# Kernel optimization log

Measured on AMD Instinct MI355X. Metric: run time of the kernel, lower is better.

## Reference

```python
import math
import jax, jax.numpy as jnp
from jax import lax
import numpy as np

D_MODEL = 2048
BATCH = 1
SEQ = 8192
DEPTH = 2
DEC_BATCH = 16
DEC_SEQ = 2048

PLE_DIM = 256
GRID_W = 64
QBLK = 128
N_BRANCH = 4
H_A = 4
DK_A = 64
DV_A = 128
H_B = 4
Q_RANK_B = 512
KV_RANK_B = 512
DN_B = 128
DR_B = 64
DV_B = 128
H_C = 4
KV_C = 2
DH_C = 128
H_D = 4
DH_D = 128
DILATIONS = ((128, 1), (512, 4), (2048, 16))
N_DIL = 3
BRANCH_W = 512
D_FF = 4 * D_MODEL
N_BUCKETS = 32
REL_MAX_DIST = 1024
N_BIAS_HEADS = H_A + N_DIL * H_D
ROPE_THETA = 10000.0
NORM_EPS = 1e-6
NEG_INF = -1e30
IN_SIZES = (H_A * 2 * DK_A, H_A * 2 * DK_A, H_A * DV_A,
            Q_RANK_B, KV_RANK_B, DR_B,
            H_C * DH_C, KV_C * DH_C, KV_C * DH_C,
            N_DIL * H_D * DH_D, H_D * DH_D, H_D * DH_D)
IN_SPLITS = tuple(int(s) for s in np.cumsum(IN_SIZES)[:-1])
IN_WIDTH = int(sum(IN_SIZES))


def rms_norm(x, g):
    xf = x.astype(jnp.float32)
    y = xf * lax.rsqrt(jnp.mean(xf * xf, axis=-1, keepdims=True) + NORM_EPS)
    return (y * g).astype(x.dtype)


def rel_bucket(rel):
    half = N_BUCKETS // 2
    exact = half // 2
    n = jnp.abs(rel)
    nf = jnp.maximum(n, 1).astype(jnp.float32)
    large = exact + (jnp.log(nf / exact) / math.log(REL_MAX_DIST / exact) * (half - exact)).astype(jnp.int32)
    large = jnp.minimum(large, half - 1)
    return jnp.where(rel > 0, half, 0) + jnp.where(n < exact, n, large)


def rope(x, pos):
    d = x.shape[-1]
    half = d // 2
    inv = jnp.power(ROPE_THETA, -2.0 * jnp.arange(half, dtype=jnp.float32) / d)
    ang = pos[:, None] * inv[None, :]
    cos = jnp.cos(ang)[:, None, :]
    sin = jnp.sin(ang)[:, None, :]
    x1 = x[..., :half].astype(jnp.float32)
    x2 = x[..., half:].astype(jnp.float32)
    return jnp.concatenate([x1 * cos - x2 * sin, x2 * cos + x1 * sin], axis=-1).astype(x.dtype)


def axial_rope(x, row, col):
    half = x.shape[-1] // 2
    return jnp.concatenate([rope(x[..., :half], row), rope(x[..., half:], col)], axis=-1)


def dense_attention(q, k, v, bias_tbl, scale):
    B, S, Hk, G, dk = q.shape
    T = k.shape[1]
    nb = S // QBLK
    qb = q.reshape(B, nb, QBLK, Hk, G, dk).transpose(1, 0, 2, 3, 4, 5)
    kpos = jnp.arange(T, dtype=jnp.int32)

    def one(args):
        qblk, idx = args
        s = jnp.einsum('bqhgd,bkhd->bhgqk', qblk, k, preferred_element_type=jnp.float32) * scale
        if bias_tbl is not None:
            qpos = idx * QBLK + jnp.arange(QBLK, dtype=jnp.int32)
            bucket = rel_bucket(kpos[None, :] - qpos[:, None])
            s = s + bias_tbl[bucket].transpose(2, 3, 0, 1)
        p = jax.nn.softmax(s, axis=-1)
        return jnp.einsum('bhgqk,bkhd->bqhgd', p.astype(v.dtype), v)

    o = lax.map(one, (qb, jnp.arange(nb, dtype=jnp.int32)))
    return o.transpose(1, 0, 2, 3, 4, 5).reshape(B, S, Hk, G, v.shape[-1])


def dilated_band_attention(q, k, v, window, dil, bias_tbl, scale):
    B, S, H, d = q.shape
    half = window // (2 * dil)
    L = S // dil
    nb = -(-L // half)
    Lp = nb * half

    def to_sub(x):
        return x.reshape(B, L, dil, H, x.shape[-1]).transpose(0, 2, 1, 3, 4)

    qs = jnp.pad(to_sub(q), ((0, 0), (0, 0), (0, Lp - L), (0, 0), (0, 0))).reshape(B, dil, nb, half, H, d)

    def key_blocks(x):
        xp = jnp.pad(to_sub(x), ((0, 0), (0, 0), (half, Lp - L + half), (0, 0), (0, 0)))
        xb = xp.reshape(B, dil, nb + 2, half, H, x.shape[-1])
        return jnp.concatenate([xb[:, :, :-2], xb[:, :, 1:-1], xb[:, :, 2:]], axis=3)

    kb = key_blocks(k)
    vb = key_blocks(v)
    s = jnp.einsum('brnqhd,brnkhd->brnhqk', qs, kb, preferred_element_type=jnp.float32) * scale
    qi = jnp.arange(half, dtype=jnp.int32)[:, None]
    kj = jnp.arange(3 * half, dtype=jnp.int32)[None, :]
    rel = kj - half - qi
    bias = bias_tbl[rel_bucket(rel * dil)].transpose(2, 0, 1)
    kpos = (jnp.arange(nb, dtype=jnp.int32)[:, None] - 1) * half + kj
    valid = (kpos >= 0) & (kpos < L)
    mask = (jnp.abs(rel) <= half)[None] & valid[:, None, :]
    s = jnp.where(mask[:, None], s + bias, NEG_INF)
    lse = jax.nn.logsumexp(s, axis=-1)
    p = jnp.exp(s - lse[..., None])
    o = jnp.einsum('brnhqk,brnkhd->brnqhd', p.astype(v.dtype), vb)
    o = o.reshape(B, dil, Lp, H, d)[:, :, :L].transpose(0, 2, 1, 3, 4).reshape(B, S, H, d)
    lse = lse.transpose(0, 1, 2, 4, 3).reshape(B, dil, Lp, H)[:, :, :L].transpose(0, 2, 1, 3).reshape(B, S, H)
    return o, lse


def diff_attention(aq, ak, av, q_g, k_g, lq1, lk1, lq2, lk2, out_g, bias_tbl, lam_init):
    B, S, _ = aq.shape
    q = rms_norm(aq.reshape(B, S, H_A, 2, DK_A), q_g)
    k = rms_norm(ak.reshape(B, S, H_A, 2, DK_A), k_g)
    v = av.reshape(B, S, H_A, DV_A)
    tbl = bias_tbl[:, :, None]
    o1 = dense_attention(q[:, :, :, 0, None], k[:, :, :, 0], v, tbl, DK_A ** -0.5)
    o2 = dense_attention(q[:, :, :, 1, None], k[:, :, :, 1], v, tbl, DK_A ** -0.5)
    lam = (jnp.exp(jnp.sum(lq1.astype(jnp.float32) * lk1.astype(jnp.float32)))
           - jnp.exp(jnp.sum(lq2.astype(jnp.float32) * lk2.astype(jnp.float32))) + lam_init)
    o = (o1 - lam.astype(o1.dtype) * o2)[:, :, :, 0]
    o = rms_norm(o, out_g) * (1.0 - lam_init)
    return o.reshape(B, S, H_A * DV_A)


def latent_attention(cq, ckv, kr, cq_g, ckv_g, w_uq, w_ukv, q_g, k_g, pos):
    B, S, _ = cq.shape
    q = (rms_norm(cq, cq_g) @ w_uq).reshape(B, S, H_B, DN_B + DR_B)
    kv = (rms_norm(ckv, ckv_g) @ w_ukv).reshape(B, S, H_B, DN_B + DV_B)
    k_nope = kv[..., :DN_B]
    v = kv[..., DN_B:]
    k = jnp.concatenate([k_nope, jnp.broadcast_to(kr[:, :, None, :], (B, S, H_B, DR_B))], axis=-1)
    q = rms_norm(q, q_g)
    k = rms_norm(k, k_g)
    q = jnp.concatenate([q[..., :DN_B], rope(q[..., DN_B:], pos)], axis=-1)
    k = jnp.concatenate([k[..., :DN_B], rope(k[..., DN_B:], pos)], axis=-1)
    o = dense_attention(q[:, :, :, None], k, v, None, (DN_B + DR_B) ** -0.5)
    return o.reshape(B, S, H_B * DV_B)


def axial_gqa(cq, ck, cv, q_g, k_g, row, col):
    B, S, _ = cq.shape
    q = axial_rope(rms_norm(cq.reshape(B, S, H_C, DH_C), q_g), row, col)
    k = axial_rope(rms_norm(ck.reshape(B, S, KV_C, DH_C), k_g), row, col)
    v = cv.reshape(B, S, KV_C, DH_C)
    o = dense_attention(q.reshape(B, S, KV_C, H_C // KV_C, DH_C), k, v, None, DH_C ** -0.5)
    return o.reshape(B, S, H_C * DH_C)


def dilated_mixture(dq, dk, dv, q_g, k_g, bias_tbl):
    B, S, _ = dq.shape
    q = rms_norm(dq.reshape(B, S, N_DIL, H_D, DH_D), q_g)
    k = rms_norm(dk.reshape(B, S, H_D, DH_D), k_g)
    v = dv.reshape(B, S, H_D, DH_D)
    outs = []
    lses = []
    for g, (window, dil) in enumerate(DILATIONS):
        o, l = dilated_band_attention(q[:, :, g], k, v, window, dil,
                                      bias_tbl[:, g * H_D:(g + 1) * H_D], DH_D ** -0.5)
        outs.append(o)
        lses.append(l)
    w = jax.nn.softmax(jnp.stack(lses), axis=0)
    o = jnp.einsum('gbsh,gbshd->bshd', w.astype(v.dtype), jnp.stack(outs))
    return o.reshape(B, S, H_D * DH_D)


def setup_inputs(seed: int = 0) -> dict:
    key = jax.random.key(seed)
    ks = iter(jax.random.split(key, 40))
    f32 = jnp.float32

    def nrm(shape, scale):
        return jax.random.normal(next(ks), shape, f32) * scale

    def gain(shape):
        return 1.0 + 0.1 * jax.random.normal(next(ks), shape, f32)

    return {
        'x_prompt': nrm((BATCH, SEQ, D_MODEL), 1.0),
        'x_sample': nrm((DEC_BATCH, DEC_SEQ, D_MODEL), 1.0),
        'p_prompt': nrm((DEPTH, BATCH, SEQ, PLE_DIM), 1.0),
        'p_sample': nrm((DEPTH, DEC_BATCH, DEC_SEQ, PLE_DIM), 1.0),
        'rel_bias': nrm((N_BUCKETS, N_BIAS_HEADS), 0.5),
        'norm_mix': gain((DEPTH, D_MODEL)),
        'w_in': nrm((DEPTH, D_MODEL, IN_WIDTH), D_MODEL ** -0.5),
        'a_q_norm': gain((DEPTH, DK_A)),
        'a_k_norm': gain((DEPTH, DK_A)),
        'a_lambda_q1': nrm((DEPTH, DK_A), 0.1),
        'a_lambda_k1': nrm((DEPTH, DK_A), 0.1),
        'a_lambda_q2': nrm((DEPTH, DK_A), 0.1),
        'a_lambda_k2': nrm((DEPTH, DK_A), 0.1),
        'a_out_norm': gain((DEPTH, DV_A)),
        'b_cq_norm': gain((DEPTH, Q_RANK_B)),
        'b_ckv_norm': gain((DEPTH, KV_RANK_B)),
        'b_w_uq': nrm((DEPTH, Q_RANK_B, H_B * (DN_B + DR_B)), Q_RANK_B ** -0.5),
        'b_w_ukv': nrm((DEPTH, KV_RANK_B, H_B * (DN_B + DV_B)), KV_RANK_B ** -0.5),
        'b_q_norm': gain((DEPTH, DN_B + DR_B)),
        'b_k_norm': gain((DEPTH, DN_B + DR_B)),
        'c_q_norm': gain((DEPTH, DH_C)),
        'c_k_norm': gain((DEPTH, DH_C)),
        'd_q_norm': gain((DEPTH, DH_D)),
        'd_k_norm': gain((DEPTH, DH_D)),
        'w_gate': nrm((DEPTH, N_BRANCH, D_MODEL, D_MODEL), D_MODEL ** -0.5),
        'w_branch': nrm((DEPTH, N_BRANCH, BRANCH_W, D_MODEL), BRANCH_W ** -0.5),
        'w_out': nrm((DEPTH, D_MODEL, D_MODEL), D_MODEL ** -0.5),
        'norm_ffn': gain((DEPTH, D_MODEL)),
        'w_ff1': nrm((DEPTH, D_MODEL, D_FF), D_MODEL ** -0.5),
        'w_ff2': nrm((DEPTH, D_FF, D_MODEL), D_FF ** -0.5),
        'norm_ple': gain((DEPTH, D_MODEL)),
        'w_ple_gate': nrm((DEPTH, D_MODEL, D_MODEL), D_MODEL ** -0.5),
        'w_ple_proj': nrm((DEPTH, PLE_DIM, D_MODEL), PLE_DIM ** -0.5),
    }


def reference(x_prompt, x_sample, p_prompt, p_sample, rel_bias, norm_mix, w_in,
# ... rest of the reference not shown
```

## Files before the change

kernel.hip:

```cpp
#include <hip/hip_runtime.h>
#include <hip/hip_cooperative_groups.h>
#include <cstdio>
#include <cstdint>
namespace cg = cooperative_groups;

#ifndef COOP
#define COOP 1
#endif
#ifndef ATTN_V2
#define ATTN_V2 1
#endif

#define LAS __attribute__((address_space(3)))
typedef unsigned short bf16_t;
typedef short bf16x8 __attribute__((ext_vector_type(8)));
typedef float f32x4 __attribute__((ext_vector_type(4)));
typedef float f32x16 __attribute__((ext_vector_type(16)));
typedef unsigned u32x4 __attribute__((ext_vector_type(4)));
typedef unsigned u32x2 __attribute__((ext_vector_type(2)));
typedef float f32x4u __attribute__((ext_vector_type(4), aligned(4)));

constexpr int DM = 2048, TALL = 40960, TP = 8192, SS = 2048;
constexpr int NP = 5120;
constexpr int TCM = 24576;
// ... 4 lines not shown
constexpr float EPS = 1e-6f;
constexpr int TABA_N = 16384, TABA_OFF = 8192, TABD_N = 2304, TABD_OFF = 1152;

constexpr size_t MiB = 1u << 20;
constexpr size_t WS_CTL = 0;
constexpr size_t WS_TABA = 64 * 1024;
constexpr size_t WS_TABD = 384 * 1024;
constexpr size_t WS_SS = 512 * 1024;
constexpr size_t WS_W = 1 * MiB;
constexpr size_t WO_IN = 0;
constexpr size_t WO_INV = WO_IN + (size_t)NP * 2048 * 2;
constexpr size_t WO_G = WO_INV + (size_t)NVT * 2048 * 2;
constexpr size_t WO_B = WO_G + (size_t)8192 * 2048 * 2;
constexpr size_t WO_O = WO_B + (size_t)8192 * 512 * 2;
constexpr size_t WO_1 = WO_O + (size_t)2048 * 2048 * 2;
constexpr size_t WO_2 = WO_1 + (size_t)8192 * 2048 * 2;
constexpr size_t WO_PG = WO_2 + (size_t)2048 * 8192 * 2;
constexpr size_t WO_PP = WO_PG + (size_t)2048 * 2048 * 2;
constexpr size_t WO_UQ = WO_PP + (size_t)2048 * 256 * 2;
constexpr size_t WO_UKN = WO_UQ + (size_t)768 * 512 * 2;
constexpr size_t WO_UKV = WO_UKN + (size_t)512 * 512 * 2;
constexpr size_t WO_END = WO_UKV + (size_t)512 * 512 * 2;
static_assert(WO_END <= 148 * MiB, "weights");
constexpr size_t WS_H = WS_W + 148 * MiB;
constexpr size_t WS_R1 = WS_H + (size_t)TCM * 2048 * 2;
constexpr size_t R1_PROJ = 0;
constexpr size_t R1_VT = R1_PROJ + (size_t)TCM * NP * 2;
constexpr size_t R1_QB = R1_VT + (size_t)NVT * TCM * 2;
constexpr size_t R1_KB = R1_QB + (size_t)TCM * 768 * 2;
constexpr size_t R1_VTB = R1_KB + (size_t)TCM * 768 * 2;
constexpr size_t R1_END = R1_VTB + (size_t)512 * TCM * 2;
static_assert(R1_END >= (size_t)TCM * 8192 * 2, "Y / FFH overlay");
constexpr size_t WS_R2 = WS_R1 + R1_END;
constexpr size_t WS_R3 = WS_R2 + (size_t)TCM * 2048 * 4;
constexpr size_t WS_END = WS_R3 + (size_t)TCM * 2048 * 2;

constexpr int LDS_BYTES = 147456;

typedef float f32x2_t __attribute__((ext_vector_type(2))); typedef __bf16 bf16x2_t __attribute__((ext_vector_type(2)));
__device__ __forceinline__ unsigned cvt_pk_bf16(float lo, float hi) { f32x2_t v = {lo, hi}; bf16x2_t b = __builtin_convertvector(v, bf16x2_t); return __builtin_bit_cast(unsigned, b); }
__device__ __forceinline__ float bf_lo(unsigned u) { return __uint_as_float(u << 16); }
__device__ __forceinline__ float bf_hi(unsigned u) { return __uint_as_float(u & 0xffff0000u); }
__device__ __forceinline__ float wave_sum(float v) {
#pragma unroll
    for (int o = 1; o < 64; o <<= 1) v += __shfl_xor(v, o);
    return v;
}
__device__ __forceinline__ float sigmoidf_fast(float x) { return __builtin_amdgcn_rcpf(1.0f + __builtin_amdgcn_exp2f(-x * LOG2E)); }
__device__ __forceinline__ const float* xrow_ptr(const float* s0, const float* s1, int m) { return m < TP ? s0 + (size_t)m * DM : s1 + (size_t)(m - TP) * DM; }

namespace pg8 {
constexpr int BM = 256, BK = 64, HALF = 128, HTB = HALF * BK * 2, STAGE_BYTES = 8 * HTB, NXCD = 8, WGM = 8;
__host__ __device__ __forceinline__ int lds_byte(int r, int c) { const int st = (r >> 4) * 2 + (c >> 5), rr = r & 15, cc = c & 31, ob = rr * 64 + cc * 2; return st * 1024 + (ob ^ (((ob >> 9) & 1) << 5)); }
__host__ __device__ __forceinline__ void stage_rc(int b, int& R, int& C) { const int st = b / 1024, sb = b % 1024, swz = sb ^ (((sb >> 9) & 1) << 5); R = (st >> 1) * 16 + swz / 64; C = (st & 1) * 32 + (swz % 64) / 2; }
__host__ __device__ __forceinline__ int perm32(int rho) { const int n = rho >> 4, i = rho & 15; return 8 * (i >> 2) + 4 * n + (i & 3); }

struct Unit { int pm, pn; long aoff; };
struct Gemm { const bf16_t* A; const bf16_t* Bt; int lda, ldb, K; };

struct Order {
    int nM, nN, nwg, G, c, rep, adiv; long astep;
    __device__ void init(int nM_, int nN_, int G_, int c_, int rep_, int adiv_, long astep_) { nM = nM_; nN = nN_; nwg = nM * nN; G = G_; c = c_; rep = rep_; adiv = adiv_; astep = astep_; }
    __device__ bool next(int i, Unit& u) const {
        const int t = i / rep, sub = i - t * rep;
        const long L = (long)t * G + c; if (L >= nwg) return false;
        int wgid = (int)L; { const int q = nwg / NXCD, r = nwg % NXCD, xcd = wgid % NXCD, off = wgid / NXCD; wgid = (xcd < r ? xcd * (q + 1) : r * (q + 1) + (xcd - r) * q) + off; }
        const int nig = WGM * nN, gid = wgid / nig, fm = gid * WGM, gsz = (nM - fm) < WGM ? (nM - fm) : WGM;
        u.pm = fm + ((wgid % nig) % gsz); const int pn = (wgid % nig) / gsz; u.pn = pn + sub * nN; u.aoff = (long)(pn / adiv) * astep; return true;
    }
};

enum { EK_BF16 = 0, EK_SPLIT192 = 1, EK_RELU2 = 2, EK_GATE = 3, EK_RES = 4, EK_PLE = 5 };
struct Epi {
    static constexpr bool PERM = true;
    int kind; bf16_t* O; long ldc; const bf16_t* Y; float* part; const float* xs0; const float* xs1; float* xout; int m0;
    bf16_t* Hout; float* ssq; const float* rsq;
    __device__ __forceinline__ void operator()(const f32x4 (&acc)[2][2][4][2], const Unit& u, int wr, int wc, int fr, int fq) const {
        const int row0 = u.pm * BM + wr * 64 + fr, col0 = u.pn * BM + wc * 32 + 8 * fq;
        if (kind <= EK_RELU2) {
#pragma unroll
            for (int ai = 0; ai < 2; ++ai)
#pragma unroll
                for (int m = 0; m < 4; ++m) { const int row = row0 + ai * HALF + m * 16;
                    float rs = 1.f; if (kind == EK_RELU2) rs = 1.0f / sqrtf(rsq[row] * (1.0f / 2048.0f) + EPS);
#pragma unroll
                    for (int bj = 0; bj < 2; ++bj) { int col = col0 + bj * HALF; f32x4 v0 = acc[ai][bj][m][0], v1 = acc[ai][bj][m][1];
                        if (kind == EK_RELU2) {
#pragma unroll
                            for (int e = 0; e < 4; ++e) { float a = fmaxf(v0[e], 0.f) * rs, b = fmaxf(v1[e], 0.f) * rs; v0[e] = a * a; v1[e] = b * b; } }
                        if (kind == EK_SPLIT192) col = (col >> 7) * 192 + (col & 127);
                        u32x4 w; w.x = cvt_pk_bf16(v0[0], v0[1]); w.y = cvt_pk_bf16(v0[2], v0[3]); w.z = cvt_pk_bf16(v1[0], v1[1]); w.w = cvt_pk_bf16(v1[2], v1[3]);
                        *(u32x4*)(O + (size_t)row * ldc + col) = w; } }
        } else if (kind == EK_GATE) {
            const int oc = u.pn * 64 + wc * 16 + 4 * fq;
#pragma unroll
            for (int ai = 0; ai < 2; ++ai)
#pragma unroll
                for (int m = 0; m < 4; ++m) { const int row = row0 + ai * HALF + m * 16;
                    const bf16_t* yp = Y + (size_t)row * 8192 + oc;
                    f32x4 r = (f32x4){0.f, 0.f, 0.f, 0.f};
#pragma unroll
                    for (int b = 0; b < 4; ++b) { const u32x2 y = *(const u32x2*)(yp + b * 2048); const f32x4 v = acc[ai][b >> 1][m][b & 1];
                        r[0] += sigmoidf_fast(v[0]) * bf_lo(y.x); r[1] += sigmoidf_fast(v[1]) * bf_hi(y.x); r[2] += sigmoidf_fast(v[2]) * bf_lo(y.y); r[3] += sigmoidf_fast(v[3]) * bf_hi(y.y); }
                    u32x2 w; w.x = cvt_pk_bf16(r[0], r[1]); w.y = cvt_pk_bf16(r[2], r[3]);
                    *(u32x2*)(O + (size_t)row * 2048 + oc) = w; }
        } else {
#pragma unroll
            for (int ai = 0; ai < 2; ++ai)
#pragma unroll
                for (int m = 0; m < 4; ++m) { const int row = row0 + ai * HALF + m * 16; const int gm = m0 + row;
                    const float* xs = xrow_ptr(xs0, xs1, gm); float* xo = xout + (size_t)gm * DM;
                    float rs = 1.f, sq = 0.f; if (kind == EK_PLE) rs = 1.0f / sqrtf(rsq[row] * (1.0f / 2048.0f) + EPS);
#pragma unroll
                    for (int bj = 0; bj < 2; ++bj) { const int col = col0 + bj * HALF; f32x4 v0 = acc[ai][bj][m][0], v1 = acc[ai][bj][m][1];
                        const f32x4 x0 = *(const f32x4*)(xs + col), x1 = *(const f32x4*)(xs + col + 4);
                        if (kind == EK_PLE) { const u32x4 y = *(const u32x4*)(Y + (size_t)row * 2048 + col); v0 = v0 * rs; v1 = v1 * rs;
                            v0[0] = sigmoidf_fast(v0[0]) * bf_lo(y.x); v0[1] = sigmoidf_fast(v0[1]) * bf_hi(y.x); v0[2] = sigmoidf_fast(v0[2]) * bf_lo(y.y); v0[3] = sigmoidf_fast(v0[3]) * bf_hi(y.y);
                            v1[0] = sigmoidf_fast(v1[0]) * bf_lo(y.z); v1[1] = sigmoidf_fast(v1[1]) * bf_hi(y.z); v1[2] = sigmoidf_fast(v1[2]) * bf_lo(y.w); v1[3] = sigmoidf_fast(v1[3]) * bf_hi(y.w); }
                        const f32x4 n0 = x0 + v0, n1 = x1 + v1;
                        *(f32x4*)(xo + col) = n0; *(f32x4*)(xo + col + 4) = n1;
                        if (Hout) { u32x4 w; w.x = cvt_pk_bf16(n0[0], n0[1]); w.y = cvt_pk_bf16(n0[2], n0[3]); w.z = cvt_pk_bf16(n1[0], n1[1]); w.w = cvt_pk_bf16(n1[2], n1[3]);
                            *(u32x4*)(Hout + (size_t)row * DM + col) = w;
                            sq += (n0[0] * n0[0] + n0[1] * n0[1]) + (n0[2] * n0[2] + n0[3] * n0[3]) + (n1[0] * n1[0] + n1[1] * n1[1]) + (n1[2] * n1[2] + n1[3] * n1[3]); } }
                    if (Hout) { sq += __shfl_xor(sq, 16); sq += __shfl_xor(sq, 32); if (fq == 0) atomicAdd(ssq + row, sq); } }
        }
    }
};

template <bool ALIGN_EPI = true>
__device__ __forceinline__ void gemm_phase(LAS unsigned char* lds, const Gemm g, const Order& S, const Epi& E, const int tid) {
    const int wid = __builtin_amdgcn_readfirstlane(tid >> 6), lane = tid & 63, wr = wid >> 2, wc = wid & 3, fr = lane & 15, fq = lane >> 4;
    const int K = g.K, nt = K / BK;
    unsigned voffA[2], voffB[2];
#pragma unroll
    for (int i = 0; i < 2; ++i) { int R, C; stage_rc(tid * 16 + i * 8192, R, C); const int Rb = Epi::PERM ? ((R & ~31) + perm32(R & 31)) : R;
        voffA[i] = (unsigned)(R * g.lda + C) * 2u; voffB[i] = (unsigned)(Rb * g.ldb + C) * 2u; }
    const size_t kstep = (size_t)(BK * 2);
    const size_t hstA = (size_t)HALF * g.lda * 2, hstB = (size_t)HALF * g.ldb * 2;
    const size_t tstA = 2 * hstA, tstB = 2 * hstB;
    const unsigned ldsw = (unsigned)wid * 1024u;
    const int aoff = lds_byte(wr * 64 + fr, fq * 8), boff = lds_byte(wc * 32 + fr, fq * 8);
#define PG8_SA(b, h) (((b) * 2 + (h)) * HTB)
#define PG8_SB(b, h) ((4 + (b) * 2 + (h)) * HTB)
#define PG8_STAGE(bufoff, gbase, voff) do { _Pragma("unroll") for (int _i = 0; _i < 2; ++_i) \
        __builtin_amdgcn_global_load_lds((const unsigned*)((const char*)(gbase) + (voff)[_i]), (LAS unsigned*)(lds + (bufoff) + ldsw + _i * 8192), 16, 0, 0); } while (0)
#define PG8_LDA(dst, b, h) do { _Pragma("unroll") for (int m = 0; m < 4; ++m) _Pragma("unroll") for (int k = 0; k < 2; ++k) dst[m][k] = *(const LAS bf16x8*)(lds + PG8_SA(b, h) + aoff + m * 2048 + k * 1024); } while (0)
#define PG8_LDB(dst, b, h) do { _Pragma("unroll") for (int n = 0; n < 2; ++n) _Pragma("unroll") for (int k = 0; k < 2; ++k) dst[n][k] = *(const LAS bf16x8*)(lds + PG8_SB(b, h) + boff + n * 2048 + k * 1024); } while (0)
#define PG8_MMA(ai, bj, At, Bt) do { __builtin_amdgcn_s_setprio(1); _Pragma("unroll") for (int m = 0; m < 4; ++m) _Pragma("unroll") for (int n = 0; n < 2; ++n) _Pragma("unroll") for (int k = 0; k < 2; ++k) \
        acc[ai][bj][m][n] = __builtin_amdgcn_mfma_f32_16x16x32_bf16(Bt[n][k], At[m][k], acc[ai][bj][m][n], 0, 0, 0); __builtin_amdgcn_s_setprio(0); } while (0)
#define PG8_WAIT_V(n) asm volatile("s_waitcnt vmcnt(" #n ")" ::: "memory")
#define PG8_WAIT_L(n) asm volatile("s_waitcnt lgkmcnt(" #n ")" ::: "memory")
#define PG8_BAR __builtin_amdgcn_s_barrier()
#define PG8_SCHED __builtin_amdgcn_sched_barrier(0)
    Unit cur, nxt; int ui = 0;
    if (!S.next(0, cur)) return;
    f32x4 acc[2][2][4][2];
#pragma unroll
// ... 102 lines not shown
    if (n0 < 5696) return PC_DK + (n0 - 5184);
    return -(768 + (n0 - 5696) + 1);
}
__device__ __forceinline__ void convert_weights(const Args& a, int layer, unsigned char* W, LAS float* scr, int gw, int ngw, int lane) {
    constexpr int I_IN = 32 * 194, I_G = 4 * 32 * 64, I_B = 4 * 8 * 64, I_O = 32 * 64, I_1 = 32 * 256, I_2 = 128 * 64, I_PG = 32 * 64, I_PPn = 4 * 64, I_UQ = 8 * 24, I_UKV = 8 * 32;
    constexpr int NIT = I_IN + I_G + I_B + I_O + I_1 + I_2 + I_PG + I_PPn + I_UQ + I_UKV;
    for (int it = gw; it < NIT; it += ngw) {
        int r = it;
        if (r < I_IN) { const int kb = r / 194, nb = r % 194; const int dr = win_row(nb * 32);
            bf16_t* dst = dr >= 0 ? (bf16_t*)(W + WO_IN) + (size_t)dr * 2048 : (bf16_t*)(W + WO_INV) + (size_t)(-dr - 1) * 2048;
            transpose_item(a.in[I_WIN] + (size_t)layer * 2048 * 6208, 6208, kb * 64, nb * 32, dst, 2048, scr, lane); continue; } r -= I_IN;
        if (r < I_G) { const int b = r / 2048, q = r % 2048, kb = q / 64, nb = q % 64;
            transpose_item(a.in[I_WG] + ((size_t)layer * 4 + b) * 2048 * 2048, 2048, kb * 64, nb * 32, (bf16_t*)(W + WO_G), 2048, scr, lane, b); continue; } r -= I_G;
        if (r < I_B) { const int b = r / 512, q = r % 512, kb = q / 64, nb = q % 64;
            transpose_item(a.in[I_WB] + ((size_t)layer * 4 + b) * 512 * 2048, 2048, kb * 64, nb * 32, (bf16_t*)(W + WO_B) + ((size_t)b * 2048 + nb * 32) * 512, 512, scr, lane); continue; } r -= I_B;
        if (r < I_O) { const int kb = r / 64, nb = r % 64;
            transpose_item(a.in[I_WO] + (size_t)layer * 2048 * 2048, 2048, kb * 64, nb * 32, (bf16_t*)(W + WO_O) + (size_t)(nb * 32) * 2048, 2048, scr, lane); continue; } r -= I_O;
        if (r < I_1) { const int kb = r / 256, nb = r % 256;
            transpose_item(a.in[I_W1] + (size_t)layer * 2048 * 8192, 8192, kb * 64, nb * 32, (bf16_t*)(W + WO_1) + (size_t)(nb * 32) * 2048, 2048, scr, lane, -1, a.in[I_NFFN] + layer * DM); continue; } r -= I_1;
        if (r < I_2) { const int kb = r / 64, nb = r % 64;
            transpose_item(a.in[I_W2] + (size_t)layer * 8192 * 2048, 2048, kb * 64, nb * 32, (bf16_t*)(W + WO_2) + (size_t)(nb * 32) * 8192, 8192, scr, lane); continue; } r -= I_2;
        if (r < I_PG) { const int kb = r / 64, nb = r % 64;
            transpose_item(a.in[I_WPG] + (size_t)layer * 2048 * 2048, 2048, kb * 64, nb * 32, (bf16_t*)(W + WO_PG) + (size_t)(nb * 32) * 2048, 2048, scr, lane, -1, a.in[I_NPLE] + layer * DM); continue; } r -= I_PG;
        if (r < I_PPn) { const int kb = r / 64, nb = r % 64;
            transpose_item(a.in[I_WPP] + (size_t)layer * 256 * 2048, 2048, kb * 64, nb * 32, (bf16_t*)(W + WO_PP) + (size_t)(nb * 32) * 256, 256, scr, lane); continue; } r -= I_PPn;
        if (r < I_UQ) { const int kb = r / 24, nb = r % 24;
            transpose_item(a.in[I_BWUQ] + (size_t)layer * 512 * 768, 768, kb * 64, nb * 32, (bf16_t*)(W + WO_UQ) + (size_t)(nb * 32) * 512, 512, scr, lane); continue; } r -= I_UQ;
        { const int kb = r / 32, nb = r % 32; const int n0 = nb * 32, h = n0 >> 8, j0 = n0 & 255;
            bf16_t* dst = j0 < 128 ? (bf16_t*)(W + WO_UKN) + (size_t)(h * 128 + j0) * 512 : (bf16_t*)(W + WO_UKV) + (size_t)(h * 128 + j0 - 128) * 512;
            transpose_item(a.in[I_BWUKV] + (size_t)layer * 512 * 1024, 1024, kb * 64, n0, dst, 512, scr, lane); }
    }
}

__device__ __forceinline__ void norm_row(const float* x, const float* g, bf16_t* out, int lane) {
    f32x4 v[8]; float s = 0.f;
#pragma unroll
    for (int j = 0; j < 8; ++j) { v[j] = *(const f32x4*)(x + 4 * lane + 256 * j); s += (v[j][0] * v[j][0] + v[j][1] * v[j][1]) + (v[j][2] * v[j][2] + v[j][3] * v[j][3]); }
    const float rs = 1.0f / sqrtf(wave_sum(s) * (1.0f / 2048.0f) + EPS);
#pragma unroll
    for (int j = 0; j < 8; ++j) { const f32x4 gg = *(const f32x4*)(g + 4 * lane + 256 * j);
        u32x2 w; w.x = cvt_pk_bf16(v[j][0] * rs * gg[0], v[j][1] * rs * gg[1]); w.y = cvt_pk_bf16(v[j][2] * rs * gg[2], v[j][3] * rs * gg[3]);
        *(u32x2*)(out + 4 * lane + 256 * j) = w; }
}
__device__ __forceinline__ void load8(const bf16_t* p, float (&f)[8]) { const u32x4 v = *(const u32x4*)p; f[0] = bf_lo(v.x); f[1] = bf_hi(v.x); f[2] = bf_lo(v.y); f[3] = bf_hi(v.y); f[4] = bf_lo(v.z); f[5] = bf_hi(v.z); f[6] = bf_lo(v.w); f[7] = bf_hi(v.w); }
__device__ __forceinline__ void store8(bf16_t* p, const float (&f)[8]) { u32x4 w; w.x = cvt_pk_bf16(f[0], f[1]); w.y = cvt_pk_bf16(f[2], f[3]); w.z = cvt_pk_bf16(f[4], f[5]); w.w = cvt_pk_bf16(f[6], f[7]); *(u32x4*)p = w; }
template <int GRP> __device__ __forceinline__ void norm8(float (&f)[8], const float* g, float scale, int lane) {
    float s = 0.f;
#pragma unroll
    for (int e = 0; e < 8; ++e) s += f[e] * f[e];
#pragma unroll
    for (int o = 1; o < GRP; o <<= 1) s += __shfl_xor(s, o);
    const float rs = scale / sqrtf(s * (1.0f / (GRP * 8)) + EPS);
    const int gi = (lane & (GRP - 1)) * 8;
#pragma unroll
    for (int e = 0; e < 8; ++e) f[e] = f[e] * rs * g[gi + e];
}
__device__ __forceinline__ float rope_inv(int i) { return __builtin_amdgcn_exp2f(-(float)i * (13.287712379549449f / 32.0f)) * 0.15915494309189535f; }
__device__ __forceinline__ void sincos_rev(float rev, float& sn, float& cs) { rev -= rintf(rev); sn = __builtin_amdgcn_sinf(rev); cs = __builtin_amdgcn_cosf(rev); }
__device__ __forceinline__ void axial_rope8(float (&f)[8], float rowpos, float colpos, int lane) {
    const int j = lane & 15, hf = j >> 3, jj = j & 7; const float pos = hf ? colpos : rowpos; const float sgn = jj < 4 ? -1.f : 1.f; const int i0 = 8 * (jj & 3);
#pragma unroll
    for (int e = 0; e < 8; ++e) { const float pv = __shfl_xor(f[e], 4); float sn, cs; sincos_rev(pos * rope_inv(i0 + e), sn, cs); f[e] = f[e] * cs + sgn * pv * sn; }
}
__device__ __forceinline__ void post1_row(const Args& a, int layer, bf16_t* P, int tseq, int lane) {
    float f[8];
    const float sA = 0.125f * LOG2E, sC = 0.08838834764831845f * LOG2E;
    load8(P + PC_AQ + 8 * lane, f); norm8<8>(f, a.in[I_AQN] + layer * 64, sA, lane); store8(P + PC_AQ + 8 * lane, f);
    load8(P + PC_AK + 8 * lane, f); norm8<8>(f, a.in[I_AKN] + layer * 64, 1.f, lane); store8(P + PC_AK + 8 * lane, f);
    load8(P + PC_BCQ + 8 * lane, f); norm8<64>(f, a.in[I_BCQN] + layer * 512, 1.f, lane); store8(P + PC_BCQ + 8 * lane, f);
    load8(P + PC_BCKV + 8 * lane, f); norm8<64>(f, a.in[I_BCKVN] + layer * 512, 1.f, lane); store8(P + PC_BCKV + 8 * lane, f);
// ... 452 lines not shown
        const unsigned gen = old / nloc;
        if (old + 1u == (gen + 1u) * nloc) {
            __builtin_amdgcn_fence(__ATOMIC_RELEASE, "agent");
            asm volatile("s_waitcnt vmcnt(0)" ::: "memory");
            const unsigned og = xb_add(&bar[XB_TOP], 1u);
            const unsigned tg = og / nx;
            if (og + 1u == (tg + 1u) * nx) xb_add(&bar[XB_TOPGEN], 1u);
            else XB_SPIN(xb_ld(&bar[XB_TOPGEN]) == tg, bar);
            __builtin_amdgcn_fence(__ATOMIC_ACQUIRE, "agent");
            xb_add(&bar[XB_XGEN(b.x)], 1u);
            asm volatile("s_waitcnt vmcnt(0)" ::: "memory");
        } else {
            XB_SPIN(xb_ld(&bar[XB_XGEN(b.x)]) == gen, bar);
            __builtin_amdgcn_fence(__ATOMIC_ACQUIRE, "agent");
            asm volatile("s_waitcnt vmcnt(0)" ::: "memory");
        }
    }
    __syncthreads();
}

__global__ void __launch_bounds__(512, 2) mega(Args a) {
    extern __shared__ __attribute__((aligned(16))) unsigned char lds_raw[];
    LAS unsigned char* lds = (LAS unsigned char*)lds_raw;
    const int G = gridDim.x, bx = blockIdx.x;
    unsigned char* ws = a.ws;
    unsigned* ctl = (unsigned*)(ws + WS_CTL);
    float* tabA = (float*)(ws + WS_TABA); float* tabD = (float*)(ws + WS_TABD);
    unsigned char* W = ws + WS_W;
    bf16_t* H = (bf16_t*)(ws + WS_H);
    bf16_t* PROJ = (bf16_t*)(ws + WS_R1 + R1_PROJ); bf16_t* VT = (bf16_t*)(ws + WS_R1 + R1_VT); bf16_t* QB = (bf16_t*)(ws + WS_R1 + R1_QB);
    bf16_t* KB = (bf16_t*)(ws + WS_R1 + R1_KB); bf16_t* VTB = (bf16_t*)(ws + WS_R1 + R1_VTB);
    bf16_t* Y = (bf16_t*)(ws + WS_R1); bf16_t* FFH = (bf16_t*)(ws + WS_R1);
    bf16_t* BR = (bf16_t*)(ws + WS_R2); float* PART = (float*)(ws + WS_R2); bf16_t* U = (bf16_t*)(ws + WS_R2);
    bf16_t* MERGED = (bf16_t*)(ws + WS_R3); bf16_t* P16 = (bf16_t*)(ws + WS_R2 + 100 * MiB);
    float* ssA = (float*)(ws + WS_SS); float* ssB = ssA + TCM;
    cg::grid_group grid = cg::this_grid();
    volatile LAS unsigned* bst = (volatile LAS unsigned*)(lds + 131072 + 64);
    if (threadIdx.x < 2) bst[threadIdx.x] = 0u;
    __syncthreads();
    XcdBarrier xbar = xcd_barrier_post(ctl + 1024, bst);

    for (int pid = a.ph_lo; pid < a.ph_hi; ++pid) {
        int tid = threadIdx.x; asm volatile("" : "+v"(tid));
        const int lane = tid & 63, wave = __builtin_amdgcn_readfirstlane(tid >> 6);
        const int gw = bx * 8 + wave, ngw = G * 8;
        const int layer = pid / 25, q = pid % 25;
        if (q == 0) {
            if (layer == 0) build_tables(a.in[I_RELB], tabA, tabD, bx * 512 + tid, G * 512);
#ifndef NO_CONV
            convert_weights(a, layer, W, (LAS float*)(lds + wave * 16384), gw, ngw, lane);
#endif
        } else {
            const int chunk = (q - 1) / 12, kidx = (q - 1) % 12; const int k = kidx < 9 ? kidx + 1 : (kidx == 9 ? 11 : (kidx == 10 ? 12 : 15));
            const int m0 = chunk == 0 ? 0 : 16384, TC = chunk == 0 ? 16384 : 24576, nMt = TC / 256;
            const float* xs0 = layer == 0 ? a.in[I_XP] : a.out; const float* xs1 = layer == 0 ? a.in[I_XS] : a.out + (size_t)TP * DM;
#ifdef NO_ROWS
            if (0) {
#else
            if (k == 1) {
#endif
                const float* g = a.in[I_NMIX] + layer * DM;
                for (int r = gw; r < TC; r += ngw) { const int m = m0 + r; norm_row(xrow_ptr(xs0, xs1, m), g, H + (size_t)r * DM, lane);
                    const float* pr = m < TP ? a.in[I_PP] + ((size_t)layer * TP + m) * 256 : a.in[I_PS] + ((size_t)layer * 32768 + (m - TP)) * 256;
                    const f32x4 v = *(const f32x4*)(pr + 4 * lane); u32x2 w; w.x = cvt_pk_bf16(v[0], v[1]); w.y = cvt_pk_bf16(v[2], v[3]); *(u32x2*)(P16 + (size_t)r * 256 + 4 * lane) = w;
                    if (lane == 0) { ssA[r] = 0.f; ssB[r] = 0.f; } }
#ifdef NO_ROWS
            } else if (0) {
#else
            } else if (k == 3 || k == 5) {
#endif
                for (int r = gw; r < TC; r += ngw) { const int m = m0 + r; const int tseq = m < TP ? m : (m - TP) % SS;
                    if (k == 3) post1_row(a, layer, PROJ + (size_t)r * NP, tseq, lane);
                    else post2_row(a, layer, QB + (size_t)r * 768, KB + (size_t)r * 768, PROJ + (size_t)r * NP, tseq, lane); }
            } else if (k == 6) {
                AttnBufs B{PROJ, VT, QB, KB, VTB, BR, tabA, tabD};
#ifndef NO_ATTN
                #if ATTN_V2
                attn2_phase(a, B, layer, chunk, ctl + 64 * (layer * 2 + chunk), tid, lane, wave, lds);
#else
                attn_phase(a, B, layer, chunk, ctl + 64 * (layer * 2 + chunk), lane, (LAS float*)(lds + wave * 16384));
#endif
#endif
            } else {
                const int njobs = (k == 2 || k == 11) ? 2 : (k == 4 ? 3 : 1);
                int coff = 0;
                for (int j = 0; j < njobs; ++j) {
                    pg8::Gemm g; pg8::Epi E; int nM = nMt, nN = 8, rep = 1, adiv = 1 << 30; long astep = 0;
                    E.kind = pg8::EK_BF16; E.O = nullptr; E.ldc = 0; E.Y = nullptr; E.part = nullptr; E.xs0 = xs0; E.xs1 = xs1; E.xout = a.out; E.m0 = m0; E.Hout = nullptr; E.ssq = nullptr; E.rsq = nullptr;
                    g.A = H; g.Bt = (const bf16_t*)(W + WO_IN); g.lda = 2048; g.ldb = 2048; g.K = 2048;
                    if (k == 2 && j == 0) { nN = NP / 256; E.O = PROJ; E.ldc = NP; }
                    else if (k == 2) { g.A = (const bf16_t*)(W + WO_INV); g.Bt = H; nM = NVT / 256; nN = nMt; E.O = VT; E.ldc = TCM; }
                    else if (k == 4 && j == 0) { g.A = PROJ + PC_BCQ; g.lda = NP; g.Bt = (const bf16_t*)(W + WO_UQ); g.ldb = 512; g.K = 512; nN = 3; E.O = QB; E.ldc = 768; }
                    else if (k == 4 && j == 1) { g.A = PROJ + PC_BCKV; g.lda = NP; g.Bt = (const bf16_t*)(W + WO_UKN); g.ldb = 512; g.K = 512; nN = 2; E.kind = pg8::EK_SPLIT192; E.O = KB; E.ldc = 768; }
                    else if (k == 4) { g.A = (const bf16_t*)(W + WO_UKV); g.lda = 512; g.Bt = PROJ + PC_BCKV; g.ldb = NP; g.K = 512; nM = 2; nN = nMt; E.O = VTB; E.ldc = TCM; }
                    else if (k == 7) { g.A = BR; g.Bt = (const bf16_t*)(W + WO_B); g.ldb = 512; g.K = 512; nN = 32; adiv = 8; astep = 1024; E.O = Y; E.ldc = 8192; }
                    else if (k == 8) { g.Bt = (const bf16_t*)(W + WO_G); nN = 32; E.kind = pg8::EK_GATE; E.O = MERGED; E.Y = Y; }
                    else if (k == 9) { g.A = MERGED; g.Bt = (const bf16_t*)(W + WO_O); E.kind = pg8::EK_RES; E.Hout = H; E.ssq = ssA; }
                    else if (k == 11 && j == 0) { g.Bt = (const bf16_t*)(W + WO_1); nN = 32; E.kind = pg8::EK_RELU2; E.O = FFH; E.ldc = 8192; E.rsq = ssA; }
                    else if (k == 11) { g.A = P16; g.lda = 256; g.Bt = (const bf16_t*)(W + WO_PP); g.ldb = 256; g.K = 256; E.O = U; E.ldc = 2048; }
                    else if (k == 12) { g.A = FFH; g.lda = 8192; g.Bt = (const bf16_t*)(W + WO_2); g.ldb = 8192; g.K = 8192; E.kind = pg8::EK_RES; E.xs0 = a.out; E.xs1 = a.out + (size_t)TP * DM; E.Hout = H; E.ssq = ssB; }
                    else { g.Bt = (const bf16_t*)(W + WO_PG); E.kind = pg8::EK_PLE; E.Y = U; E.xs0 = a.out; E.xs1 = a.out + (size_t)TP * DM; E.rsq = ssB; }
                    pg8::Order S; S.init(nM, nN, G, (bx + G - coff) % G, rep, adiv, astep);
#ifndef NO_GEMM
                    pg8::gemm_phase<true>(lds, g, S, E, tid);
#endif
                    coff = (coff + (nM * nN) % G) % G;
                }
            }
        }
        if (pid + 1 < a.ph_hi) { if (pid == a.ph_lo) grid.sync(); else xcd_barrier(xbar); }
    }
}

extern "C" void kernel_launch(void* const* d_in, const int* in_sizes, int n_in, void* d_out, int out_size, void* d_ws, size_t ws_size, hipStream_t stream) {
    static int grid = 0;
    if (grid == 0) {
        if (n_in != 33 || out_size != TALL * DM || ws_size < WS_END) { fprintf(stderr, "kernel_launch: unexpected shapes (n_in %d out %d ws %zu need %zu)\n", n_in, out_size, ws_size, (size_t)WS_END); grid = -1; return; }
        int dev = 0, cus = 0, per_cu = 0;
        hipGetDevice(&dev); hipDeviceGetAttribute(&cus, hipDeviceAttributeMultiprocessorCount, dev);
        if (hipFuncSetAttribute((const void*)mega, hipFuncAttributeMaxDynamicSharedMemorySize, LDS_BYTES) != hipSuccess) { fprintf(stderr, "kernel_launch: hipFuncSetAttribute failed\n"); grid = -1; return; }
        if (hipOccupancyMaxActiveBlocksPerMultiprocessor(&per_cu, (const void*)mega, 512, LDS_BYTES) != hipSuccess || per_cu < 1) per_cu = 1;
        (void)hipGetLastError();
        grid = cus * per_cu;
        if (grid <= 0) grid = 256;
    }
    if (grid < 0) return;
    hipMemsetAsync((char*)d_ws + WS_CTL, 0, 32768, stream);
    Args a{};
    for (int i = 0; i < 33; ++i) a.in[i] = (const float*)d_in[i];
    a.out = (float*)d_out; a.ws = (unsigned char*)d_ws;
    constexpr int NPH = 50;
#if COOP
    a.ph_lo = 0; a.ph_hi = NPH;
    void* args[] = {&a};
// ... 7 lines not shown
```

Measured before the change: 16.43 ms.

## Keep residual stream in bf16 workspace and replace row-norm atomics with partials

The residual stream between phases is now kept as a bf16 buffer instead of fp32 in the output, and is written back as fp32 only at the final layer's PLE epilogue. This halves the residual read/write traffic in the GEMM epilogues. Row sum-of-squares are now stored as per-tile partials (32 per row) instead of atomicAdd into a zeroed array, and are reduced inside the consuming epilogue. Epilogue global loads are also batched ahead of the math. In exchange the residual is rounded to bf16 between sublayers, which lowers precision, and the FFN1 A operand now reads the raw residual XB instead of H.

```diff
diff --git a/kernel.hip b/kernel.hip
--- a/kernel.hip
+++ b/kernel.hip
@@ -60,8 +60,9 @@
 constexpr size_t R1_END = R1_VTB + (size_t)512 * TCM * 2;
 static_assert(R1_END >= (size_t)TCM * 8192 * 2, "Y / FFH overlay");
 constexpr size_t WS_R2 = WS_R1 + R1_END;
-constexpr size_t WS_R3 = WS_R2 + (size_t)TCM * 2048 * 4;
-constexpr size_t WS_END = WS_R3 + (size_t)TCM * 2048 * 2;
+constexpr size_t WS_XB = WS_R2 + (size_t)TCM * 2048 * 4;
+constexpr size_t WS_SSP = WS_XB + (size_t)TALL * 2048 * 2;
+constexpr size_t WS_END = WS_SSP + 2 * (size_t)TCM * 32 * 4;
 
 constexpr int LDS_BYTES = 147456;
 
@@ -98,19 +99,29 @@
     }
 };
 
+__device__ __forceinline__ float row_rs(const float* p, int fq) {
+    const f32x4 v0 = *(const f32x4*)(p + 8 * fq), v1 = *(const f32x4*)(p + 8 * fq + 4);
+    float t = ((v0[0] + v0[1]) + (v0[2] + v0[3])) + ((v1[0] + v1[1]) + (v1[2] + v1[3]));
+    t += __shfl_xor(t, 16); t += __shfl_xor(t, 32);
+    return 1.0f / sqrtf(t * (1.0f / 2048.0f) + EPS);
+}
 enum { EK_BF16 = 0, EK_SPLIT192 = 1, EK_RELU2 = 2, EK_GATE = 3, EK_RES = 4, EK_PLE = 5 };
 struct Epi {
     static constexpr bool PERM = true;
-    int kind; bf16_t* O; long ldc; const bf16_t* Y; float* part; const float* xs0; const float* xs1; float* xout; int m0;
-    bf16_t* Hout; float* ssq; const float* rsq;
+    int kind; bf16_t* O; long ldc; const bf16_t* Y;
+    const bf16_t* xin; bf16_t* xob; float* xof; float* ssq; const float* rsq;
     __device__ __forceinline__ void operator()(const f32x4 (&acc)[2][2][4][2], const Unit& u, int wr, int wc, int fr, int fq) const {
         const int row0 = u.pm * BM + wr * 64 + fr, col0 = u.pn * BM + wc * 32 + 8 * fq;
         if (kind <= EK_RELU2) {
+            float rsv[2][4];
 #pragma unroll
             for (int ai = 0; ai < 2; ++ai)
 #pragma unroll
-                for (int m = 0; m < 4; ++m) { const int row = row0 + ai * HALF + m * 16;
-                    float rs = 1.f; if (kind == EK_RELU2) rs = 1.0f / sqrtf(rsq[row] * (1.0f / 2048.0f) + EPS);
+                for (int m = 0; m < 4; ++m) rsv[ai][m] = (kind == EK_RELU2) ? row_rs(rsq + (size_t)(row0 + ai * HALF + m * 16) * 32, fq) : 1.f;
+#pragma unroll
+            for (int ai = 0; ai < 2; ++ai)
+#pragma unroll
+                for (int m = 0; m < 4; ++m) { const int row = row0 + ai * HALF + m * 16; const float rs = rsv[ai][m];
 #pragma unroll
                     for (int bj = 0; bj < 2; ++bj) { int col = col0 + bj * HALF; f32x4 v0 = acc[ai][bj][m][0], v1 = acc[ai][bj][m][1];
                         if (kind == EK_RELU2) {
@@ -122,35 +133,48 @@
         } else if (kind == EK_GATE) {
             const int oc = u.pn * 64 + wc * 16 + 4 * fq;
 #pragma unroll
-            for (int ai = 0; ai < 2; ++ai)
+            for (int ai = 0; ai < 2; ++ai) {
+                u32x2 yv[4][4];
+#pragma unroll
+                for (int m = 0; m < 4; ++m) { const bf16_t* yp = Y + (size_t)(row0 + ai * HALF + m * 16) * 8192 + oc;
+#pragma unroll
+                    for (int b = 0; b < 4; ++b) yv[m][b] = *(const u32x2*)(yp + b * 2048); }
 #pragma unroll
                 for (int m = 0; m < 4; ++m) { const int row = row0 + ai * HALF + m * 16;
-                    const bf16_t* yp = Y + (size_t)row * 8192 + oc;
                     f32x4 r = (f32x4){0.f, 0.f, 0.f, 0.f};
 #pragma unroll
-                    for (int b = 0; b < 4; ++b) { const u32x2 y = *(const u32x2*)(yp + b * 2048); const f32x4 v = acc[ai][b >> 1][m][b & 1];
+                    for (int b = 0; b < 4; ++b) { const u32x2 y = yv[m][b]; const f32x4 v = acc[ai][b >> 1][m][b & 1];
                         r[0] += sigmoidf_fast(v[0]) * bf_lo(y.x); r[1] += sigmoidf_fast(v[1]) * bf_hi(y.x); r[2] += sigmoidf_fast(v[2]) * bf_lo(y.y); r[3] += sigmoidf_fast(v[3]) * bf_hi(y.y); }
                     u32x2 w; w.x = cvt_pk_bf16(r[0], r[1]); w.y = cvt_pk_bf16(r[2], r[3]);
                     *(u32x2*)(O + (size_t)row * 2048 + oc) = w; }
+            }
         } else {
 #pragma unroll
-            for (int ai = 0; ai < 2; ++ai)
-#pragma unroll
-                for (int m = 0; m < 4; ++m) { const int row = row0 + ai * HALF + m * 16; const int gm = m0 + row;
-                    const float* xs = xrow_ptr(xs0, xs1, gm); float* xo = xout + (size_t)gm * DM;
-                    float rs = 1.f, sq = 0.f; if (kind == EK_PLE) rs = 1.0f / sqrtf(rsq[row] * (1.0f / 2048.0f) + EPS);
+            for (int aq = 0; aq < 4; ++aq) { const int ai = aq >> 1, mb = (aq & 1) * 2;
+                u32x4 xv[4][2], yv[4][2]; float rsv[4];
+#pragma unroll
+                for (int m = mb; m < mb + 2; ++m) { const int row = row0 + ai * HALF + m * 16;
+                    rsv[m] = (kind == EK_PLE) ? row_rs(rsq + (size_t)row * 32, fq) : 1.f;
+#pragma unroll
+                    for (int bj = 0; bj < 2; ++bj) { const int col = col0 + bj * HALF; xv[m][bj] = *(const u32x4*)(xin + (size_t)row * DM + col);
+                        if (kind == EK_PLE) yv[m][bj] = *(const u32x4*)(Y + (size_t)row * 2048 + col); } }
+#pragma unroll
+                for (int m = mb; m < mb + 2; ++m) { const int row = row0 + ai * HALF + m * 16; const float rs = rsv[m]; float sq = 0.f;
 #pragma unroll
                     for (int bj = 0; bj < 2; ++bj) { const int col = col0 + bj * HALF; f32x4 v0 = acc[ai][bj][m][0], v1 = acc[ai][bj][m][1];
-                        const f32x4 x0 = *(const f32x4*)(xs + col), x1 = *(const f32x4*)(xs + col + 4);
-                        if (kind == EK_PLE) { const u32x4 y = *(const u32x4*)(Y + (size_t)row * 2048 + col); v0 = v0 * rs; v1 = v1 * rs;
+                        const u32x4 xb = xv[m][bj];
+                        if (kind == EK_PLE) { const u32x4 y = yv[m][bj]; v0 = v0 * rs; v1 = v1 * rs;
                             v0[0] = sigmoidf_fast(v0[0]) * bf_lo(y.x); v0[1] = sigmoidf_fast(v0[1]) * bf_hi(y.x); v0[2] = sigmoidf_fast(v0[2]) * bf_lo(y.y); v0[3] = sigmoidf_fast(v0[3]) * bf_hi(y.y);
                             v1[0] = sigmoidf_fast(v1[0]) * bf_lo(y.z); v1[1] = sigmoidf_fast(v1[1]) * bf_hi(y.z); v1[2] = sigmoidf_fast(v1[2]) * bf_lo(y.w); v1[3] = sigmoidf_fast(v1[3]) * bf_hi(y.w); }
-                        const f32x4 n0 = x0 + v0, n1 = x1 + v1;
-                        *(f32x4*)(xo + col) = n0; *(f32x4*)(xo + col + 4) = n1;
-                        if (Hout) { u32x4 w; w.x = cvt_pk_bf16(n0[0], n0[1]); w.y = cvt_pk_bf16(n0[2], n0[3]); w.z = cvt_pk_bf16(n1[0], n1[1]); w.w = cvt_pk_bf16(n1[2], n1[3]);
-                            *(u32x4*)(Hout + (size_t)row * DM + col) = w;
-                            sq += (n0[0] * n0[0] + n0[1] * n0[1]) + (n0[2] * n0[2] + n0[3] * n0[3]) + (n1[0] * n1[0] + n1[1] * n1[1]) + (n1[2] * n1[2] + n1[3] * n1[3]); } }
-                    if (Hout) { sq += __shfl_xor(sq, 16); sq += __shfl_xor(sq, 32); if (fq == 0) atomicAdd(ssq + row, sq); } }
+                        f32x4 n0, n1;
+                        n0[0] = bf_lo(xb.x) + v0[0]; n0[1] = bf_hi(xb.x) + v0[1]; n0[2] = bf_lo(xb.y) + v0[2]; n0[3] = bf_hi(xb.y) + v0[3];
+                        n1[0] = bf_lo(xb.z) + v1[0]; n1[1] = bf_hi(xb.z) + v1[1]; n1[2] = bf_lo(xb.w) + v1[2]; n1[3] = bf_hi(xb.w) + v1[3];
+                        if (xof) { *(f32x4*)(xof + (size_t)row * DM + col) = n0; *(f32x4*)(xof + (size_t)row * DM + col + 4) = n1; }
+                        else { u32x4 w; w.x = cvt_pk_bf16(n0[0], n0[1]); w.y = cvt_pk_bf16(n0[2], n0[3]); w.z = cvt_pk_bf16(n1[0], n1[1]); w.w = cvt_pk_bf16(n1[2], n1[3]);
+                            *(u32x4*)(xob + (size_t)row * DM + col) = w; }
+                        if (ssq) sq += (n0[0] * n0[0] + n0[1] * n0[1]) + (n0[2] * n0[2] + n0[3] * n0[3]) + (n1[0] * n1[0] + n1[1] * n1[1]) + (n1[2] * n1[2] + n1[3] * n1[3]); }
+                    if (ssq) { sq += __shfl_xor(sq, 16); sq += __shfl_xor(sq, 32); if (fq == 0) ssq[(size_t)row * 32 + u.pn * 4 + wc] = sq; } }
+            }
         }
     }
 };
@@ -319,10 +343,22 @@
     }
 }
 
-__device__ __forceinline__ void norm_row(const float* x, const float* g, bf16_t* out, int lane) {
+__device__ __forceinline__ void norm_row_bf(const bf16_t* x, const float* g, bf16_t* out, int lane) {
     f32x4 v[8]; float s = 0.f;
 #pragma unroll
-    for (int j = 0; j < 8; ++j) { v[j] = *(const f32x4*)(x + 4 * lane + 256 * j); s += (v[j][0] * v[j][0] + v[j][1] * v[j][1]) + (v[j][2] * v[j][2] + v[j][3] * v[j][3]); }
+    for (int j = 0; j < 8; ++j) { const u32x2 u = *(const u32x2*)(x + 4 * lane + 256 * j); v[j][0] = bf_lo(u.x); v[j][1] = bf_hi(u.x); v[j][2] = bf_lo(u.y); v[j][3] = bf_hi(u.y);
+        s += (v[j][0] * v[j][0] + v[j][1] * v[j][1]) + (v[j][2] * v[j][2] + v[j][3] * v[j][3]); }
+    const float rs = 1.0f / sqrtf(wave_sum(s) * (1.0f / 2048.0f) + EPS);
+#pragma unroll
+    for (int j = 0; j < 8; ++j) { const f32x4 gg = *(const f32x4*)(g + 4 * lane + 256 * j);
+        u32x2 w; w.x = cvt_pk_bf16(v[j][0] * rs * gg[0], v[j][1] * rs * gg[1]); w.y = cvt_pk_bf16(v[j][2] * rs * gg[2], v[j][3] * rs * gg[3]);
+        *(u32x2*)(out + 4 * lane + 256 * j) = w; }
+}
+__device__ __forceinline__ void norm_row(const float* x, const float* g, bf16_t* out, int lane, bf16_t* xb) {
+    f32x4 v[8]; float s = 0.f;
+#pragma unroll
+    for (int j = 0; j < 8; ++j) { v[j] = *(const f32x4*)(x + 4 * lane + 256 * j); s += (v[j][0] * v[j][0] + v[j][1] * v[j][1]) + (v[j][2] * v[j][2] + v[j][3] * v[j][3]);
+        u32x2 w; w.x = cvt_pk_bf16(v[j][0], v[j][1]); w.y = cvt_pk_bf16(v[j][2], v[j][3]); *(u32x2*)(xb + 4 * lane + 256 * j) = w; }
     const float rs = 1.0f / sqrtf(wave_sum(s) * (1.0f / 2048.0f) + EPS);
 #pragma unroll
     for (int j = 0; j < 8; ++j) { const f32x4 gg = *(const f32x4*)(g + 4 * lane + 256 * j);
@@ -841,8 +877,8 @@
     bf16_t* KB = (bf16_t*)(ws + WS_R1 + R1_KB); bf16_t* VTB = (bf16_t*)(ws + WS_R1 + R1_VTB);
     bf16_t* Y = (bf16_t*)(ws + WS_R1); bf16_t* FFH = (bf16_t*)(ws + WS_R1);
     bf16_t* BR = (bf16_t*)(ws + WS_R2); float* PART = (float*)(ws + WS_R2); bf16_t* U = (bf16_t*)(ws + WS_R2);
-    bf16_t* MERGED = (bf16_t*)(ws + WS_R3); bf16_t* P16 = (bf16_t*)(ws + WS_R2 + 100 * MiB);
-    float* ssA = (float*)(ws + WS_SS); float* ssB = ssA + TCM;
+    bf16_t* MERGED = (bf16_t*)(ws + WS_R2); bf16_t* P16 = (bf16_t*)(ws + WS_R2 + 100 * MiB); bf16_t* XB = (bf16_t*)(ws + WS_XB);
+    float* ssA = (float*)(ws + WS_SSP); float* ssB = ssA + (size_t)TCM * 32;
     cg::grid_group grid = cg::this_grid();
     volatile LAS unsigned* bst = (volatile LAS unsigned*)(lds + 131072 + 64);
     if (threadIdx.x < 2) bst[threadIdx.x] = 0u;
@@ -862,17 +898,18 @@
         } else {
             const int chunk = (q - 1) / 12, kidx = (q - 1) % 12; const int k = kidx < 9 ? kidx + 1 : (kidx == 9 ? 11 : (kidx == 10 ? 12 : 15));
             const int m0 = chunk == 0 ? 0 : 16384, TC = chunk == 0 ? 16384 : 24576, nMt = TC / 256;
-            const float* xs0 = layer == 0 ? a.in[I_XP] : a.out; const float* xs1 = layer == 0 ? a.in[I_XS] : a.out + (size_t)TP * DM;
 #ifdef NO_ROWS
             if (0) {
 #else
             if (k == 1) {
 #endif
                 const float* g = a.in[I_NMIX] + layer * DM;
-                for (int r = gw; r < TC; r += ngw) { const int m = m0 + r; norm_row(xrow_ptr(xs0, xs1, m), g, H + (size_t)r * DM, lane);
+                for (int r = gw; r < TC; r += ngw) { const int m = m0 + r;
+                    if (layer == 0) norm_row(xrow_ptr(a.in[I_XP], a.in[I_XS], m), g, H + (size_t)r * DM, lane, XB + (size_t)m * DM);
+                    else norm_row_bf(XB + (size_t)m * DM, g, H + (size_t)r * DM, lane);
                     const float* pr = m < TP ? a.in[I_PP] + ((size_t)layer * TP + m) * 256 : a.in[I_PS] + ((size_t)layer * 32768 + (m - TP)) * 256;
                     const f32x4 v = *(const f32x4*)(pr + 4 * lane); u32x2 w; w.x = cvt_pk_bf16(v[0], v[1]); w.y = cvt_pk_bf16(v[2], v[3]); *(u32x2*)(P16 + (size_t)r * 256 + 4 * lane) = w;
-                    if (lane == 0) { ssA[r] = 0.f; ssB[r] = 0.f; } }
+                }
 #ifdef NO_ROWS
             } else if (0) {
 #else
@@ -895,7 +932,8 @@
                 int coff = 0;
                 for (int j = 0; j < njobs; ++j) {
                     pg8::Gemm g; pg8::Epi E; int nM = nMt, nN = 8, rep = 1, adiv = 1 << 30; long astep = 0;
-                    E.kind = pg8::EK_BF16; E.O = nullptr; E.ldc = 0; E.Y = nullptr; E.part = nullptr; E.xs0 = xs0; E.xs1 = xs1; E.xout = a.out; E.m0 = m0; E.Hout = nullptr; E.ssq = nullptr; E.rsq = nullptr;
+                    E.kind = pg8::EK_BF16; E.O = nullptr; E.ldc = 0; E.Y = nullptr; E.xin = nullptr; E.xob = nullptr; E.xof = nullptr; E.ssq = nullptr; E.rsq = nullptr;
+                    bf16_t* XBc = XB + (size_t)m0 * DM;
                     g.A = H; g.Bt = (const bf16_t*)(W + WO_IN); g.lda = 2048; g.ldb = 2048; g.K = 2048;
                     if (k == 2 && j == 0) { nN = NP / 256; E.O = PROJ; E.ldc = NP; }
                     else if (k == 2) { g.A = (const bf16_t*)(W + WO_INV); g.Bt = H; nM = NVT / 256; nN = nMt; E.O = VT; E.ldc = TCM; }
@@ -904,11 +942,11 @@
                     else if (k == 4) { g.A = (const bf16_t*)(W + WO_UKV); g.lda = 512; g.Bt = PROJ + PC_BCKV; g.ldb = NP; g.K = 512; nM = 2; nN = nMt; E.O = VTB; E.ldc = TCM; }
                     else if (k == 7) { g.A = BR; g.Bt = (const bf16_t*)(W + WO_B); g.ldb = 512; g.K = 512; nN = 32; adiv = 8; astep = 1024; E.O = Y; E.ldc = 8192; }
                     else if (k == 8) { g.Bt = (const bf16_t*)(W + WO_G); nN = 32; E.kind = pg8::EK_GATE; E.O = MERGED; E.Y = Y; }
-                    else if (k == 9) { g.A = MERGED; g.Bt = (const bf16_t*)(W + WO_O); E.kind = pg8::EK_RES; E.Hout = H; E.ssq = ssA; }
-                    else if (k == 11 && j == 0) { g.Bt = (const bf16_t*)(W + WO_1); nN = 32; E.kind = pg8::EK_RELU2; E.O = FFH; E.ldc = 8192; E.rsq = ssA; }
+                    else if (k == 9) { g.A = MERGED; g.Bt = (const bf16_t*)(W + WO_O); E.kind = pg8::EK_RES; E.xin = XBc; E.xob = XBc; E.ssq = ssA; }
+                    else if (k == 11 && j == 0) { g.A = XBc; g.Bt = (const bf16_t*)(W + WO_1); nN = 32; E.kind = pg8::EK_RELU2; E.O = FFH; E.ldc = 8192; E.rsq = ssA; }
                     else if (k == 11) { g.A = P16; g.lda = 256; g.Bt = (const bf16_t*)(W + WO_PP); g.ldb = 256; g.K = 256; E.O = U; E.ldc = 2048; }
-                    else if (k == 12) { g.A = FFH; g.lda = 8192; g.Bt = (const bf16_t*)(W + WO_2); g.ldb = 8192; g.K = 8192; E.kind = pg8::EK_RES; E.xs0 = a.out; E.xs1 = a.out + (size_t)TP * DM; E.Hout = H; E.ssq = ssB; }
-                    else { g.Bt = (const bf16_t*)(W + WO_PG); E.kind = pg8::EK_PLE; E.Y = U; E.xs0 = a.out; E.xs1 = a.out + (size_t)TP * DM; E.rsq = ssB; }
+                    else if (k == 12) { g.A = FFH; g.lda = 8192; g.Bt = (const bf16_t*)(W + WO_2); g.ldb = 8192; g.K = 8192; E.kind = pg8::EK_RES; E.xin = XBc; E.xob = H; E.ssq = ssB; }
+                    else { g.Bt = (const bf16_t*)(W + WO_PG); E.kind = pg8::EK_PLE; E.Y = U; E.xin = H; E.rsq = ssB; if (layer == 1) E.xof = a.out + (size_t)m0 * DM; else E.xob = XBc; }
                     pg8::Order S; S.init(nM, nN, G, (bx + G - coff) % G, rep, adiv, astep);
 #ifndef NO_GEMM
                     pg8::gemm_phase<true>(lds, g, S, E, tid);
```

Result: faster. 16.10 ms (-2.0%).
